# Optimization experiments

Hardware: AMD Instinct MI355X
Metric: run time of the kernel (lower is better)

## Reference

```python
import math
import jax, jax.numpy as jnp
from jax import lax
import numpy as np

D_MODEL = 1024
BATCH = 2
SEQ = 8192
DEPTH = 2

NORM_EPS = 1e-6
MASK_VALUE = -1e30
D_FF = 2816
N_BRANCHES = 4
BRANCH_WIDTH = 512

HG_HEADS = 4
HG_KDIM = 128
HG_VDIM = BRANCH_WIDTH // HG_HEADS
HG_CHUNK = 64

S5_GROUP = 16
S5_GROUPS = BRANCH_WIDTH // S5_GROUP
S5_STATE = 64
S5_DT_MIN = 1e-3
S5_DT_MAX = 1e-1

CONV_CH = BRANCH_WIDTH
CONV_WIDTH = 31

ATT_HEAD_DIM = 128
ATT_CONFIGS = ((128, 1), (512, 4), (2048, 16))
ATT_GROUPS = len(ATT_CONFIGS)
ATT_HEADS_PER_GROUP = BRANCH_WIDTH // ATT_HEAD_DIM
ATT_HEADS = ATT_GROUPS * ATT_HEADS_PER_GROUP
ATT_QBLOCK = 128
ROPE_THETA = 500000.0
ROPE_DIM = ATT_HEAD_DIM // 4

IN_SPLITS = (HG_HEADS * HG_KDIM, HG_HEADS * HG_KDIM, HG_HEADS * HG_VDIM, HG_HEADS * HG_VDIM,
             BRANCH_WIDTH, 2 * CONV_CH, 3 * ATT_HEADS * ATT_HEAD_DIM, N_BRANCHES * D_MODEL)
IN_WIDTH = int(sum(IN_SPLITS))
IN_SPLIT_POINTS = tuple(int(v) for v in np.cumsum(IN_SPLITS)[:-1])


def _rmsnorm(x, gain):
    xf = x.astype(jnp.float32)
    y = xf * lax.rsqrt(jnp.mean(xf * xf, axis=-1, keepdims=True) + NORM_EPS)
    return (y * gain.astype(jnp.float32)).astype(x.dtype)


def _layernorm(x, gain, bias):
    xf = x.astype(jnp.float32)
    xc = xf - jnp.mean(xf, axis=-1, keepdims=True)
    var = jnp.mean(xc * xc, axis=-1, keepdims=True)
    y = xc * lax.rsqrt(var + NORM_EPS) * gain.astype(jnp.float32) + bias.astype(jnp.float32)
    return y.astype(x.dtype)


def _swiglu(x, w_gate, w_up, w_down):
    return (jax.nn.silu(x @ w_gate) * (x @ w_up)) @ w_down


def _hgrn2(q, f, i, g, lb, gnorm):
    f32 = jnp.float32
    Bsz, L, _ = q.shape
    n_chunks = L // HG_CHUNK
    f = f.astype(f32)
    lb = lb.astype(f32)
    qf = jax.nn.silu(q.astype(f32)) * (HG_KDIM ** -0.5)
    kf = (1.0 - lb) * jax.nn.sigmoid(-f)
    logf = jnp.log(lb + (1.0 - lb) * jax.nn.sigmoid(f))

    def heads(t, d):
        return t.reshape(Bsz, n_chunks, HG_CHUNK, HG_HEADS, d).transpose(1, 0, 3, 2, 4)

    qs, ks, gs = heads(qf, HG_KDIM), heads(kf, HG_KDIM), heads(logf, HG_KDIM)
    vs = heads(i.astype(f32), HG_VDIM)
    causal = jnp.tril(jnp.ones((HG_CHUNK, HG_CHUNK), dtype=bool))[:, :, None]

    def chunk_step(state, inp):
        qc, kc, vc, gc = inp
        b = jnp.cumsum(gc, axis=2)
        o_inter = jnp.einsum('bhck,bhkv->bhcv', qc * jnp.exp(b), state)
        rel = b[:, :, :, None, :] - b[:, :, None, :, :]
        decay = jnp.where(causal, jnp.exp(jnp.minimum(rel, 0.0)), 0.0)
        att = jnp.einsum('bhtk,bhsk,bhtsk->bhts', qc, kc, decay)
        o_intra = jnp.einsum('bhts,bhsv->bhtv', att, vc)
        b_last = b[:, :, -1:, :]
        new_state = jnp.exp(b_last[:, :, 0, :])[..., None] * state + jnp.einsum(
            'bhsk,bhsv->bhkv', kc * jnp.exp(b_last - b), vc)
        return new_state, o_inter + o_intra

    s0 = jnp.zeros((Bsz, HG_HEADS, HG_KDIM, HG_VDIM), f32)
    _, o = lax.scan(chunk_step, s0, (qs, ks, vs, gs))
    o = o.transpose(1, 0, 3, 2, 4).reshape(Bsz, L, HG_HEADS, HG_VDIM)
    o = o * lax.rsqrt(jnp.mean(o * o, axis=-1, keepdims=True) + NORM_EPS)
    o = o * gnorm.astype(f32).reshape(HG_HEADS, HG_VDIM)
    o = o.reshape(Bsz, L, HG_HEADS * HG_VDIM) * jax.nn.silu(g.astype(f32))
    return o.astype(q.dtype)


def _s5(u, a_re, a_im, log_dt, b_re, b_im, c_re, c_im, d_skip, w_glu):
    f32 = jnp.float32
    Bsz, L, _ = u.shape
    uf = u.astype(f32)
    a_re = a_re.astype(f32)
    a_im = a_im.astype(f32)
    b_re, b_im, c_re, c_im = (t.astype(f32) for t in (b_re, b_im, c_re, c_im))
    dt = jnp.exp(log_dt.astype(f32))[:, None]
    mag = jnp.exp(a_re * dt)
    ab_re = mag * jnp.cos(a_im * dt)
    ab_im = mag * jnp.sin(a_im * dt)
    den = a_re * a_re + a_im * a_im
    zr = ((ab_re - 1.0) * a_re + ab_im * a_im) / den
    zi = (ab_im * a_re - (ab_re - 1.0) * a_im) / den
    bb_re = zr[..., None] * b_re - zi[..., None] * b_im
    bb_im = zr[..., None] * b_im + zi[..., None] * b_re
    ug = uf.reshape(Bsz, L, S5_GROUPS, S5_GROUP)
    bu_re = jnp.einsum('blgc,gpc->blgp', ug, bb_re)
    bu_im = jnp.einsum('blgc,gpc->blgp', ug, bb_im)
    abar_re = jnp.broadcast_to(ab_re, bu_re.shape)
    abar_im = jnp.broadcast_to(ab_im, bu_im.shape)

    def combine(e1, e2):
        a1r, a1i, b1r, b1i = e1
        a2r, a2i, b2r, b2i = e2
        return (a2r * a1r - a2i * a1i, a2r * a1i + a2i * a1r,
                a2r * b1r - a2i * b1i + b2r, a2r * b1i + a2i * b1r + b2i)

    _, _, xr, xi = lax.associative_scan(combine, (abar_re, abar_im, bu_re, bu_im), axis=1)
    y = jnp.einsum('blgp,gcp->blgc', xr, c_re) - jnp.einsum('blgp,gcp->blgc', xi, c_im)
    y = y.reshape(Bsz, L, BRANCH_WIDTH) + d_skip.astype(f32) * uf
    z = jax.nn.gelu(y)
    za, zg = jnp.split(z @ w_glu.astype(f32), 2, axis=-1)
    return (za * jax.nn.sigmoid(zg)).astype(u.dtype)


def _conformer_conv(u, conv_w, conv_b, ln_g, ln_b):
    a, b = jnp.split(u, 2, axis=-1)
    z = a * jax.nn.sigmoid(b)
    z = lax.conv_general_dilated(
        z, conv_w[:, None, :].astype(z.dtype), window_strides=(1,),
        padding=((CONV_WIDTH - 1, 0),), dimension_numbers=('NWC', 'WIO', 'NWC'),
        feature_group_count=CONV_CH) + conv_b
    z = _layernorm(z, ln_g, ln_b)
    return jax.nn.silu(z)


def _partial_rope(x, positions):
    half = ROPE_DIM // 2
    inv_freq = ROPE_THETA ** (-jnp.arange(half, dtype=jnp.float32) / half)
    ang = positions.astype(jnp.float32)[..., None] * inv_freq
    cos = jnp.cos(ang)[:, :, None, :]
    sin = jnp.sin(ang)[:, :, None, :]
    xr = x[..., :ROPE_DIM].astype(jnp.float32)
    x1, x2 = xr[..., :half], xr[..., half:]
    rot = jnp.concatenate([x1 * cos - x2 * sin, x2 * cos + x1 * sin], axis=-1)
    return jnp.concatenate([rot.astype(x.dtype), x[..., ROPE_DIM:]], axis=-1)


def _strided_window_attention(q, k, v, window, dilation):
    f32 = jnp.float32
    Bsz, L, H, Dh = q.shape
    span = window // dilation
    n_sub = L // dilation
    nb = -(-n_sub // ATT_QBLOCK)
    pad = nb * ATT_QBLOCK - n_sub

    def gather(t):
        t = t.reshape(Bsz, n_sub, dilation, H, Dh).transpose(0, 2, 3, 1, 4)
        t = jnp.pad(t, ((0, 0), (0, 0), (0, 0), (0, pad), (0, 0)))
        return t.reshape(Bsz, dilation, H, nb, ATT_QBLOCK, Dh)

    def with_prev(t):
        prev = jnp.pad(t, ((0, 0), (0, 0), (0, 0), (1, 0), (0, 0), (0, 0)))[:, :, :, :-1]
        return jnp.concatenate([prev, t], axis=4)

    qb = gather(q)
    kk = with_prev(gather(k))
    vv = with_prev(gather(v))
    s = jnp.einsum('brhnqe,brhnke->brhnqk', qb, kk,
                   preferred_element_type=f32) * (Dh ** -0.5)
    qi = jnp.arange(ATT_QBLOCK)[:, None]
    kj = jnp.arange(2 * ATT_QBLOCK)[None, :]
    rel = ATT_QBLOCK + qi - kj
    band = (rel >= 0) & (rel <= span)
    not_first = jnp.arange(nb)[:, None, None] > 0
    valid = band[None] & (not_first | (kj[None] >= ATT_QBLOCK))
    s = jnp.where(valid, s, MASK_VALUE)
    lse = jax.nn.logsumexp(s, axis=-1)
    p = jnp.where(valid, jnp.exp(s - lse[..., None]), 0.0)
    o = jnp.einsum('brhnqk,brhnke->brhnqe', p, vv.astype(f32))
    o = o.reshape(Bsz, dilation, H, nb * ATT_QBLOCK, Dh)[:, :, :, :n_sub]
    o = o.transpose(0, 3, 1, 2, 4).reshape(Bsz, L, H, Dh)
    lse = lse.reshape(Bsz, dilation, H, nb * ATT_QBLOCK)[:, :, :, :n_sub]
    lse = lse.transpose(0, 3, 1, 2).reshape(Bsz, L, H)
    return o, lse


def _dilated_attention(qkv, positions):
    Bsz, L, _ = qkv.shape
    qkv = qkv.reshape(Bsz, L, 3, ATT_HEADS, ATT_HEAD_DIM)
    q = _partial_rope(qkv[:, :, 0], positions)
    k = _partial_rope(qkv[:, :, 1], positions)
    v = qkv[:, :, 2]
    outs, lses = [], []
    for gi, (window, dilation) in enumerate(ATT_CONFIGS):
        sl = slice(gi * ATT_HEADS_PER_GROUP, (gi + 1) * ATT_HEADS_PER_GROUP)
        o, lse = _strided_window_attention(q[:, :, sl], k[:, :, sl], v[:, :, sl], window, dilation)
        outs.append(o)
        lses.append(lse)
    w = jax.nn.softmax(jnp.stack(lses, axis=0), axis=0)
    out = jnp.sum(w[..., None] * jnp.stack(outs, axis=0), axis=0)
    return out.reshape(Bsz, L, ATT_HEADS_PER_GROUP * ATT_HEAD_DIM).astype(qkv.dtype)


def setup_inputs(seed: int = 0) -> dict:
    key = jax.random.key(seed)
    ks = iter(jax.random.split(key, 48))
    f32 = jnp.float32

    def nrm(shape, scale):
        return scale * jax.random.normal(next(ks), shape, f32)

    def gain(shape):
        return 1.0 + nrm(shape, 0.01)

    x = jax.random.normal(next(ks), (BATCH, SEQ, D_MODEL), f32)
    offsets = jax.random.randint(next(ks), (BATCH, 1), 0, 4096)
    positions = (offsets + jnp.arange(SEQ)[None, :]).astype(jnp.int32)
    a_im_base = jnp.pi * jnp.arange(S5_STATE, dtype=f32)
    return {
        'x': x,
        'positions': positions,
        'ffn1_norm': gain((DEPTH, D_MODEL)),
        'ffn1_w_gate': nrm((DEPTH, D_MODEL, D_FF), D_MODEL ** -0.5),
        'ffn1_w_up': nrm((DEPTH, D_MODEL, D_FF), D_MODEL ** -0.5),
        'ffn1_w_down': nrm((DEPTH, D_FF, D_MODEL), D_FF ** -0.5),
        'mix_norm': gain((DEPTH, D_MODEL)),
        'w_in': nrm((DEPTH, D_MODEL, IN_WIDTH), D_MODEL ** -0.5),
        'hg_lb_logits': nrm((DEPTH, HG_HEADS * HG_KDIM), 0.1),
        'hg_gnorm': gain((DEPTH, HG_HEADS * HG_VDIM)),
        's5_a_re': -0.5 + nrm((DEPTH, S5_GROUPS, S5_STATE), 0.01),
        's5_a_im': a_im_base + nrm((DEPTH, S5_GROUPS, S5_STATE), 0.01),
        's5_log_dt': jax.random.uniform(next(ks), (DEPTH, S5_GROUPS), f32,
                                        math.log(S5_DT_MIN), math.log(S5_DT_MAX)),
        's5_b_re': nrm((DEPTH, S5_GROUPS, S5_STATE, S5_GROUP), (2 * S5_GROUP) ** -0.5),
        's5_b_im': nrm((DEPTH, S5_GROUPS, S5_STATE, S5_GROUP), (2 * S5_GROUP) ** -0.5),
        's5_c_re': nrm((DEPTH, S5_GROUPS, S5_GROUP, S5_STATE), (2 * S5_STATE) ** -0.5),
        's5_c_im': nrm((DEPTH, S5_GROUPS, S5_GROUP, S5_STATE), (2 * S5_STATE) ** -0.5),
        's5_d': nrm((DEPTH, BRANCH_WIDTH), 1.0),
        's5_w_glu': nrm((DEPTH, BRANCH_WIDTH, 2 * BRANCH_WIDTH), BRANCH_WIDTH ** -0.5),
# ... rest of the reference not shown
```

## Files before the change

### kernel.hip

```cpp
#include <hip/hip_runtime.h>
#include <hip/hip_cooperative_groups.h>
#include <cstdio>
#include <cstdint>
namespace cg = cooperative_groups;

#define LAS __attribute__((address_space(3)))
typedef unsigned short bf16_t;
typedef short bf16x8 __attribute__((ext_vector_type(8)));
typedef float f32x4 __attribute__((ext_vector_type(4)));
typedef float f32x2 __attribute__((ext_vector_type(2)));
typedef unsigned u32x4 __attribute__((ext_vector_type(4)));
typedef unsigned u32x2 __attribute__((ext_vector_type(2)));

constexpr int BATCH = 2, SEQ = 8192, TOK = BATCH * SEQ, DM = 1024, DFF = 2816, NLAYER = 2, INW = 12288;
constexpr float NORM_EPS = 1e-6f;

__device__ __forceinline__ unsigned f2bf(float f) { unsigned u = __builtin_bit_cast(unsigned, f); return (u + 0x7fffu + ((u >> 16) & 1u)) >> 16; }
__device__ __forceinline__ float bf2f(unsigned b) { return __builtin_bit_cast(float, b << 16); }
__device__ __forceinline__ unsigned pk2(float lo, float hi) { return f2bf(lo) | (f2bf(hi) << 16); }
__device__ __forceinline__ float bflo(unsigned w) { return __builtin_bit_cast(float, w << 16); }
__device__ __forceinline__ float bfhi(unsigned w) { return __builtin_bit_cast(float, w & 0xffff0000u); }
__device__ __forceinline__ float sigm(float x) { return 1.f / (1.f + __expf(-x)); }
__device__ __forceinline__ float siluf(float x) { return x / (1.f + __expf(-x)); }
__device__ __forceinline__ float gelu_tanh(float x) { const float y = 0.7978845608028654f * (x + 0.044715f * x * x * x); const float t = 1.f - 2.f / (1.f + __expf(2.f * y)); return 0.5f * x * (1.f + t); }
__device__ __forceinline__ float wave_sum(float v) {
#pragma unroll
    for (int o = 1; o < 64; o <<= 1) v += __shfl_xor(v, o);
    return v;
}
#define LDS_WAIT() asm volatile("s_waitcnt lgkmcnt(0)" ::: "memory")

namespace pg8 {
#define PG8_LAS __attribute__((address_space(3)))
constexpr int BM = 256, BK = 64, HALF = 128, HTB = HALF * BK * 2  , STAGE_BYTES = 8 * HTB, NXCD = 8, WGM = 8;

__host__ __device__ __forceinline__ int lds_byte(int r, int c) { const int st = (r >> 4) * 2 + (c >> 5), rr = r & 15, cc = c & 31, ob = rr * 64 + cc * 2; return st * 1024 + (ob ^ (((ob >> 9) & 1) << 5)); }
__host__ __device__ __forceinline__ void stage_rc(int b, int& R, int& C) { const int st = b / 1024, sb = b % 1024, swz = sb ^ (((sb >> 9) & 1) << 5); R = (st >> 1) * 16 + swz / 64; C = (st & 1) * 32 + (swz % 64) / 2; }
__host__ __device__ __forceinline__ int perm32(int rho) { const int n = rho >> 4, i = rho & 15; return 8 * (i >> 2) + 4 * n + (i & 3); }

struct Unit { int pm, pn, grp, aux; size_t aoff, boff; };
struct Gemm { const bf16_t* A; const bf16_t* Bt; int lda, ldb, K; };

struct StaticOrder {
    int nM, nN, nwg, G, c, lda, ldb;
    __device__ __forceinline__ void init(int M, int N, int G_, int c_, int lda_, int ldb_) { nM = M / BM; nN = N / BM; nwg = nM * nN; G = G_; c = c_; lda = lda_; ldb = ldb_; }
    __device__ __forceinline__ bool next(int i, Unit& u) const {
        const long L = (long)i * G + c; if (L >= nwg) return false;
        int wgid = (int)L; { const int q = nwg / NXCD, r = nwg % NXCD, xcd = wgid % NXCD, off = wgid / NXCD; wgid = (xcd < r ? xcd * (q + 1) : r * (q + 1) + (xcd - r) * q) + off; }
        const int nig = WGM * nN, gid = wgid / nig, fm = gid * WGM, gsz = (nM - fm) < WGM ? (nM - fm) : WGM;
        u.pm = fm + ((wgid % nig) % gsz); u.pn = (wgid % nig) / gsz; u.grp = 0; u.aux = 0;
        u.aoff = (size_t)u.pm * 256 * lda * 2; u.boff = (size_t)u.pn * 256 * ldb * 2; return true;
    }
    __device__ __forceinline__ void a_ready(const Unit&) const {}
    __device__ __forceinline__ void done(const Unit&) const {}
};
struct BranchOrder {
    StaticOrder so;
    __device__ __forceinline__ void init(int G_, int c_) { so.init(TOK, 1024, G_, c_, 512, 512); }
    __device__ __forceinline__ bool next(int i, Unit& u) const {
        const long L = (long)i * so.G + so.c; if (L >= 1024) return false;
        const int k = (int)(L >> 8); StaticOrder s2 = so; s2.G = 256; s2.c = (int)(L & 255);
        if (!s2.next(0, u)) return false;
        u.grp = k; u.aoff += (size_t)k * TOK * 512 * 2; u.boff += (size_t)k * 1024 * 512 * 2; return true;
    }
    __device__ __forceinline__ void a_ready(const Unit&) const {}
    __device__ __forceinline__ void done(const Unit&) const {}
};
struct S5eOrder {
    int G, c;
    __device__ __forceinline__ bool next(int i, Unit& u) const {
        const long L = (long)i * G + c; if (L >= 64) return false;
        const int g = (int)L >> 1, pm = (int)L & 1; u.pm = pm; u.pn = 0; u.grp = g; u.aux = 0;
        u.aoff = ((size_t)(g * 512 + pm * 256) * 640 + 128) * 2; u.boff = (size_t)g * 256 * 512 * 2; return true;
    }
    __device__ __forceinline__ void a_ready(const Unit&) const {}
    __device__ __forceinline__ void done(const Unit&) const {}
};
struct S5mOrder {
    int G, c;
    __device__ __forceinline__ bool next(int i, Unit& u) const {
        const long L = (long)i * G + c; if (L >= 128) return false;
        const int g = (int)L >> 2, pm = ((int)L >> 1) & 1, pn = (int)L & 1; u.pm = pm; u.pn = pn; u.grp = g; u.aux = 0;
        u.aoff = (size_t)(g * 512 + pm * 256) * 640 * 2; u.boff = (size_t)(g * 512 + pn * 256) * 640 * 2; return true;
    }
    __device__ __forceinline__ void a_ready(const Unit&) const {}
    __device__ __forceinline__ void done(const Unit&) const {}
};

struct VtOrder {
    int gi, idx;
    __device__ __forceinline__ bool next(int i, Unit& u) const {
        if (i > 0 || idx < 0) return false;
        const int sh = 2 * gi, pm = idx & 1, rest = idx >> 1, b = rest >> 5, r5 = rest & 31, pos0 = r5 * 256, res = pos0 >> (13 - sh), idx0 = pos0 & ((8192 >> sh) - 1), tok0 = (idx0 << sh) + res;
        u.pm = pm; u.pn = r5; u.grp = gi | (b << 2); u.aux = pos0;
        u.aoff = (size_t)(3072 + gi * 512 + pm * 256) * 1024 * 2; u.boff = (size_t)(b * SEQ + tok0) * 1024 * 2; return true;
    }
    __device__ __forceinline__ void a_ready(const Unit&) const {}
    __device__ __forceinline__ void done(const Unit&) const {}
};

typedef __bf16 bf16x2_t __attribute__((ext_vector_type(2)));
__device__ __forceinline__ unsigned cvt_pk_bf16(float lo, float hi) { const f32x2 v = {lo, hi}; const bf16x2_t b = __builtin_convertvector(v, bf16x2_t); return __builtin_bit_cast(unsigned, b); }
__device__ __forceinline__ u32x4 pack8(const f32x4& v0, const f32x4& v1) { u32x4 w; w.x = cvt_pk_bf16(v0[0], v0[1]); w.y = cvt_pk_bf16(v0[2], v0[3]); w.z = cvt_pk_bf16(v1[0], v1[1]); w.w = cvt_pk_bf16(v1[2], v1[3]); return w; }

template <int MODE> struct EpiGated {
    static constexpr bool PERM = true, AFTER_DRAIN = false;
    bf16_t* O; int ldo; const float* ssq;
// ... 591 lines not shown
            if (og + 1u == (tg + 1u) * nx) xb_add(&bar[XB_TOPGEN], 1u);
            else XB_SPIN(xb_ld(&bar[XB_TOPGEN]) == tg, bar);
            __builtin_amdgcn_fence(__ATOMIC_ACQUIRE, "agent");
            xb_add(&bar[XB_XGEN(b.x)], 1u);
            asm volatile("s_waitcnt vmcnt(0)" ::: "memory");
        } else {
            XB_SPIN(xb_ld(&bar[XB_XGEN(b.x)]) == gen, bar);
            __builtin_amdgcn_fence(__ATOMIC_ACQUIRE, "agent");
            asm volatile("s_waitcnt vmcnt(0)" ::: "memory");
        }
    }
    __syncthreads();
}

__device__ __forceinline__ float hg_lb(const Ctx& c, int l, int col) {
    if (l == 0) return 0.f;
    const float z0 = INP(c, 8)[col], z1 = INP(c, 8)[512 + col], m = fmaxf(z0, z1), e0 = expf(z0 - m), e1 = expf(z1 - m);
    return e1 / (e0 + e1);
}
__device__ __forceinline__ unsigned short bf1(float x) { return (unsigned short)(pg8::cvt_pk_bf16(x, x) & 0xffffu); }
__device__ __forceinline__ void hg_stage_tile(const bf16_t* src, int row0, int h, LAS bf16_t* dst, int tid) {
#pragma unroll
    for (int i = 0; i < 2; ++i) { const int id = tid + NTHREADS * i, s = id >> 4, cc = id & 15;
        *(LAS u32x4*)(dst + s * 136 + cc * 8) = *(const u32x4*)(src + (size_t)(row0 + s) * 512 + h * 128 + cc * 8); }
}
__device__ __forceinline__ void hg_logf(const LAS bf16_t* fr, float lbv, int k, int rg, LAS float* bL, LAS float* seg, float (&kk)[16]) {
    float run = 0.f;
#pragma unroll
    for (int j = 0; j < 16; ++j) { const int s = rg * 16 + j; const float f = bf2f(fr[s * 136 + k]);
        const float ex = __expf(-f), sg = __builtin_amdgcn_rcpf(1.f + ex);
        const float lf = __logf(lbv + (1.f - lbv) * sg);
        kk[j] = (1.f - lbv) * ex * sg; run += lf; bL[s * 129 + k] = run; }
    seg[rg * 128 + k] = run;
}
__device__ __forceinline__ void hg_load_vT(const bf16_t* hv, int row0, int h, LAS bf16_t* vT, int wave, int lane) {
    u32x4 v[2];
#pragma unroll
    for (int i = 0; i < 2; ++i) v[i] = *(const u32x4*)(hv + (size_t)(row0 + lane) * 512 + h * 128 + (wave + 8 * i) * 8);
#pragma unroll
    for (int i = 0; i < 2; ++i) { const int cc = wave + 8 * i; const unsigned vw[4] = {v[i].x, v[i].y, v[i].z, v[i].w};
#pragma unroll
        for (int e = 0; e < 4; ++e) { vT[(cc * 8 + 2 * e) * 72 + lane] = (bf16_t)(vw[e] & 0xffffu); vT[(cc * 8 + 2 * e + 1) * 72 + lane] = (bf16_t)(vw[e] >> 16); } }
}
constexpr int HG1_KDT = 35072, HG1_VT = 53504, HG1_FR = 71936;
__device__ __forceinline__ void phase_hg1(const Ctx& c, int l) {
    LAS float* bL = (LAS float*)c.lds; LAS float* seg = bL + 64 * 129;
    LAS bf16_t* kdT = (LAS bf16_t*)(c.lds + HG1_KDT); LAS bf16_t* vT = (LAS bf16_t*)(c.lds + HG1_VT); LAS bf16_t* fr = (LAS bf16_t*)(c.lds + HG1_FR);
    const bf16_t* hf = (const bf16_t*)(c.ws + R_HQ) + (size_t)TOK * 512; const bf16_t* hv = hf + (size_t)TOK * 512;
    bf16_t* hst = (bf16_t*)(c.ws + R_HST); float* hgd = (float*)(c.ws + WS_HGD);
    const int k = c.tid & 127, rg = c.tid >> 7, r = c.lane & 15, q = c.lane >> 4;
    for (int unit = c.bid; unit < 1024; unit += c.G) {
        const int b = unit >> 9, n = (unit >> 2) & 127, h = unit & 3, row0 = b * SEQ + n * 64, col = h * 128 + k;
        const float lbv = hg_lb(c, l, col);
        float kk[16];
        hg_stage_tile(hf, row0, h, fr, c.tid);
        hg_load_vT(hv, row0, h, vT, c.wave, c.lane);
        __syncthreads();
        hg_logf(fr, lbv, k, rg, bL, seg, kk);
        __syncthreads();
        float pre = 0.f;
        for (int s = 0; s < rg; ++s) pre += seg[s * 128 + k];
        const float blast = (seg[k] + seg[128 + k]) + (seg[256 + k] + seg[384 + k]);
        unsigned w[8];
#pragma unroll
        for (int j = 0; j < 8; ++j) { const int s = rg * 16 + 2 * j;
            const float b0 = bL[s * 129 + k] + pre, b1 = bL[(s + 1) * 129 + k] + pre;
            w[j] = pg8::cvt_pk_bf16(kk[2 * j] * __expf(blast - b0), kk[2 * j + 1] * __expf(blast - b1)); }
        { LAS u32x4* d = (LAS u32x4*)(kdT + k * 72 + rg * 16); d[0] = (u32x4){w[0], w[1], w[2], w[3]}; d[1] = (u32x4){w[4], w[5], w[6], w[7]}; }
        if (rg == 0) hgd[unit * 128 + k] = __expf(blast);
        __syncthreads();
        f32x4 acc[1][8];
#pragma unroll
        for (int nt = 0; nt < 8; ++nt) acc[0][nt] = (f32x4){0.f, 0.f, 0.f, 0.f};
        wave_mma<1, 8, 2>(acc, vT + (16 * c.wave) * 72, 72, kdT, 72, c.lane);
        bf16_t* dst = hst + (size_t)unit * 16384;
#pragma unroll
        for (int nt = 0; nt < 8; ++nt)
#pragma unroll
            for (int j = 0; j < 4; ++j) dst[(16 * c.wave + 4 * q + j) * 128 + nt * 16 + r] = bf1(acc[0][nt][j]);
        __syncthreads();
    }
}
__device__ __forceinline__ void phase_hg2(const Ctx& c) {
    bf16_t* hst = (bf16_t*)(c.ws + R_HST); const float* hgd = (const float*)(c.ws + WS_HGD);
    for (int idx = c.bid * NTHREADS + c.tid; idx < 65536; idx += c.G * NTHREADS) {
        const int bh = idx >> 13, e2 = idx & 8191, b = bh >> 2, h = bh & 3, kc = (e2 * 2) & 127;
        float s0 = 0.f, s1 = 0.f;
        for (int n0 = 0; n0 < 128; n0 += 16) {
            unsigned u[16]; f32x2 d[16];
#pragma unroll
            for (int i = 0; i < 16; ++i) { const int unit = (b * 128 + n0 + i) * 4 + h; u[i] = ((const unsigned*)(hst + (size_t)unit * 16384))[e2]; d[i] = *(const f32x2*)(hgd + unit * 128 + kc); }
#pragma unroll
            for (int i = 0; i < 16; ++i) { const int unit = (b * 128 + n0 + i) * 4 + h; ((unsigned*)(hst + (size_t)unit * 16384))[e2] = pk2(s0, s1);
                s0 = d[i][0] * s0 + bflo(u[i]); s1 = d[i][1] * s1 + bfhi(u[i]); }
        }
    }
}
constexpr int HG3_QD = 35072, HG3_ST = 52480, HG3_QT = 87296, HG3_KT = 104704, HG3_P = 122112, HG3_VT = 131328;
static_assert(HG3_VT + 128 * 72 * 2 <= LDS_BYTES, "hg3 LDS map");
__device__ __forceinline__ void phase_hg3(const Ctx& c, int l) {
    LAS float* bL = (LAS float*)c.lds; LAS float* seg = bL + 64 * 129;
    LAS bf16_t* qd = (LAS bf16_t*)(c.lds + HG3_QD); LAS bf16_t* ST = (LAS bf16_t*)(c.lds + HG3_ST); LAS bf16_t* qt = (LAS bf16_t*)(c.lds + HG3_QT);
    LAS bf16_t* kt = (LAS bf16_t*)(c.lds + HG3_KT); LAS bf16_t* P = (LAS bf16_t*)(c.lds + HG3_P); LAS bf16_t* vT = (LAS bf16_t*)(c.lds + HG3_VT);
    const bf16_t* hq = (const bf16_t*)(c.ws + R_HQ); const bf16_t* hf = hq + (size_t)TOK * 512; const bf16_t* hv = hf + (size_t)TOK * 512; const bf16_t* hg = hv + (size_t)TOK * 512;
    const bf16_t* hst = (const bf16_t*)(c.ws + R_HST); bf16_t* ya = (bf16_t*)(c.ws + WS_Y);
    const float* gnorm = INP(c, 9) + l * 512;
    const int k = c.tid & 127, rg = c.tid >> 7, r = c.lane & 15, q = c.lane >> 4, w = c.wave;
    for (int unit = c.bid; unit < 1024; unit += c.G) {
        const int b = unit >> 9, n = (unit >> 2) & 127, h = unit & 3, row0 = b * SEQ + n * 64, col = h * 128 + k;
        const float lbv = hg_lb(c, l, col);
        float kk[16];
        hg_stage_tile(hf, row0, h, qt, c.tid);
        hg_stage_tile(hq, row0, h, kt, c.tid);
        hg_load_vT(hv, row0, h, vT, c.wave, c.lane);
#pragma unroll
        for (int i = 0; i < 4; ++i) { const int id = c.tid + NTHREADS * i, v = id >> 4, cc = id & 15;
            *(LAS u32x4*)(ST + v * 136 + cc * 8) = *(const u32x4*)(hst + (size_t)unit * 16384 + v * 128 + cc * 8); }
        __syncthreads();
        hg_logf(qt, lbv, k, rg, bL, seg, kk);
        __syncthreads();
        float pre = 0.f;
        for (int s = 0; s < rg; ++s) pre += seg[s * 128 + k];
        const float bref = bL[31 * 129 + k] + seg[k];
#pragma unroll
        for (int j = 0; j < 16; ++j) { const int s = rg * 16 + j; const float bv = bL[s * 129 + k] + pre;
            const float qf = siluf(bf2f(kt[s * 136 + k])) * 0.08838834764831845f;
            qd[s * 136 + k] = bf1(qf * __expf(bv));
            qt[s * 136 + k] = bf1(qf * __expf(fminf(bv - bref, 80.f)));
            kt[s * 136 + k] = bf1(kk[j] * __expf(fminf(bref - bv, 80.f))); }
        __syncthreads();
        {
            f32x4 a2[1][2] = {{(f32x4){0.f, 0.f, 0.f, 0.f}, (f32x4){0.f, 0.f, 0.f, 0.f}}};
            wave_mma<1, 2, 4>(a2, qt + (16 * (w >> 1)) * 136, 136, kt + (32 * (w & 1)) * 136, 136, c.lane);
#pragma unroll
            for (int nt = 0; nt < 2; ++nt)
#pragma unroll
                for (int j = 0; j < 4; ++j) { const int t = 16 * (w >> 1) + 4 * q + j, s = 32 * (w & 1) + nt * 16 + r; P[t * 72 + s] = bf1(s <= t ? a2[0][nt][j] : 0.f); }
        }
        __syncthreads();
        {
            f32x4 a4[1][4];
#pragma unroll
            for (int nt = 0; nt < 4; ++nt) a4[0][nt] = (f32x4){0.f, 0.f, 0.f, 0.f};
            wave_mma<1, 4, 4>(a4, qd + (16 * (w >> 1)) * 136, 136, ST + (64 * (w & 1)) * 136, 136, c.lane);
            wave_mma<1, 4, 2>(a4, P + (16 * (w >> 1)) * 72, 72, vT + (64 * (w & 1)) * 72, 72, c.lane);
#pragma unroll
            for (int nt = 0; nt < 4; ++nt)
#pragma unroll
                for (int j = 0; j < 4; ++j) bL[(16 * (w >> 1) + 4 * q + j) * 129 + 64 * (w & 1) + nt * 16 + r] = a4[0][nt][j];
        }
        __syncthreads();
        {
            const int t = c.tid >> 3, v0 = (c.tid & 7) * 16; float o[16]; float ss = 0.f;
#pragma unroll
            for (int e = 0; e < 16; ++e) { o[e] = bL[t * 129 + v0 + e]; ss += o[e] * o[e]; }
            ss += __shfl_xor(ss, 1); ss += __shfl_xor(ss, 2); ss += __shfl_xor(ss, 4);
            const float rs = 1.f / sqrtf(ss * (1.f / 128.f) + NORM_EPS);
            const bf16_t* gp = hg + (size_t)(row0 + t) * 512 + h * 128 + v0; const u32x4 g0 = *(const u32x4*)gp, g1 = *(const u32x4*)(gp + 8);
            const unsigned gw[8] = {g0.x, g0.y, g0.z, g0.w, g1.x, g1.y, g1.z, g1.w}; unsigned ow[8];
#pragma unroll
            for (int e = 0; e < 8; ++e) { const float ga = bflo(gw[e]), gb = bfhi(gw[e]);
                ow[e] = pg8::cvt_pk_bf16(o[2 * e] * rs * gnorm[h * 128 + v0 + 2 * e] * siluf(ga), o[2 * e + 1] * rs * gnorm[h * 128 + v0 + 2 * e + 1] * siluf(gb)); }
            bf16_t* yp = ya + (size_t)(row0 + t) * 512 + h * 128 + v0;
            *(u32x4*)yp = (u32x4){ow[0], ow[1], ow[2], ow[3]}; *(u32x4*)(yp + 8) = (u32x4){ow[4], ow[5], ow[6], ow[7]};
        }
        __syncthreads();
    }
}

__device__ __forceinline__ void phase_s5scan(const Ctx& c) {
    const int idx = c.bid * NTHREADS + c.tid;
    if (idx >= 4096) return;
    const int b = idx >> 11, g = (idx >> 6) & 31, p = idx & 63;
    const float* a32 = (const float*)(c.ws + WS_A32) + (g * 64 + p) * 2; const float ar = a32[0], ai = a32[1];
    bf16_t* s5A = (bf16_t*)(c.ws + R_S5A); const float* E = (const float*)(c.ws + WS_S5E);
    float xr = 0.f, xi = 0.f;
    for (int n0 = 0; n0 < 256; n0 += 32) {
        float er[32], ei[32];
#pragma unroll
        for (int i = 0; i < 32; ++i) { const size_t row = (size_t)g * 512 + b * 256 + n0 + i; er[i] = E[row * 128 + p]; ei[i] = E[row * 128 + 64 + p]; }
#pragma unroll
        for (int i = 0; i < 32; ++i) { const size_t row = (size_t)g * 512 + b * 256 + n0 + i; s5A[row * 640 + p] = (bf16_t)f2bf(xr); s5A[row * 640 + 64 + p] = (bf16_t)f2bf(xi);
            const float nr = ar * xr - ai * xi + er[i], ni = ar * xi + ai * xr + ei[i]; xr = nr; xi = ni; }
    }
}

constexpr int AT_VT = 256 * 136 * 2, AT_P = AT_VT + 128 * 264 * 2, AT_RS = AT_P + 8 * 16 * 72 * 2;
static_assert(AT_RS + 256 * 4 <= XB_LDS_OFF, "attention LDS map");
__device__ __forceinline__ void phase_attn(const Ctx& c, const float* ssq) {
    LAS bf16_t* Ks = (LAS bf16_t*)c.lds; LAS bf16_t* Vts = (LAS bf16_t*)(c.lds + AT_VT); LAS bf16_t* Pw = (LAS bf16_t*)(c.lds + AT_P) + c.wave * (16 * 72); LAS float* rsL = (LAS float*)(c.lds + AT_RS);
    bf16_t* qkv = (bf16_t*)(c.ws + R_QKV); float* lse = (float*)(c.ws + WS_LSE);
    const int r = c.lane & 15, q4 = c.lane >> 4, w = c.wave;
    for (int unit = c.bid; unit < 1536; unit += c.G) {
        const int bh = unit >> 6, pos0 = (unit & 63) * 128, b = bh / 12, h = bh % 12, sh = 2 * (h >> 2), res = pos0 >> (13 - sh), i0 = pos0 & ((8192 >> sh) - 1);
        bf16_t* qb = qkv + (size_t)bh * SEQ * 128; const bf16_t* kb = qkv + QKV_WHICH + (size_t)bh * SEQ * 128; const bf16_t* vb = qkv + 2 * QKV_WHICH + (size_t)bh * SEQ * 128;
        bf16x8 qf[4];
#pragma unroll
        for (int kk = 0; kk < 4; ++kk) qf[kk] = *(const bf16x8*)(qb + (size_t)(pos0 + 16 * w + r) * 128 + kk * 32 + q4 * 8);
        {
            u32x4 kv[8], vv[8];
#pragma unroll
            for (int i = 0; i < 8; ++i) { const int id = c.tid + NTHREADS * i; kv[i] = *(const u32x4*)(kb + ((long)pos0 - 128 + (id >> 4)) * 128 + (id & 15) * 8); }
#pragma unroll
            for (int i = 0; i < 8; ++i) { const int id = c.tid + NTHREADS * i; vv[i] = *(const u32x4*)(vb + (long)(id >> 5) * SEQ + pos0 - 128 + (id & 31) * 8); }
#pragma unroll
            for (int i = 0; i < 8; ++i) { const int id = c.tid + NTHREADS * i; *(LAS u32x4*)(Ks + (id >> 4) * 136 + (id & 15) * 8) = kv[i]; }
#pragma unroll
            for (int i = 0; i < 8; ++i) { const int id = c.tid + NTHREADS * i; *(LAS u32x4*)(Vts + (id >> 5) * 264 + (id & 31) * 8) = vv[i]; }
            if (c.tid < 256) { const int j = i0 - 128 + c.tid; rsL[c.tid] = j >= 0 ? rsqrtf(ssq[b * SEQ + (j << sh) + res] * (1.f / DM) + NORM_EPS) : 0.f; }
        }
        __syncthreads();
        f32x4 s[16];
#pragma unroll
        for (int nt = 0; nt < 16; ++nt) s[nt] = (f32x4){0.f, 0.f, 0.f, 0.f};
#pragma unroll
        for (int kk = 0; kk < 4; ++kk)
#pragma unroll
            for (int nt = 0; nt < 16; ++nt) { const bf16x8 kf = *(const LAS bf16x8*)(Ks + (nt * 16 + r) * 136 + kk * 32 + q4 * 8); s[nt] = __builtin_amdgcn_mfma_f32_16x16x32_bf16(qf[kk], kf, s[nt], 0, 0, 0); }
        float mx[4];
#pragma unroll
        for (int j = 0; j < 4; ++j) { const int qi = 16 * w + 4 * q4 + j; float m = -1e30f;
#pragma unroll
            for (int nt = 0; nt < 16; ++nt) { const int kk = nt * 16 + r; const bool ok = (kk >= qi) && (kk <= qi + 128) && (i0 > 0 || kk >= 128); const float v = ok ? s[nt][j] : -1e30f; s[nt][j] = v; m = fmaxf(m, v); }
            m = fmaxf(m, __shfl_xor(m, 1)); m = fmaxf(m, __shfl_xor(m, 2)); m = fmaxf(m, __shfl_xor(m, 4)); m = fmaxf(m, __shfl_xor(m, 8)); mx[j] = m; }
        float ls[4] = {0.f, 0.f, 0.f, 0.f};
        f32x4 o[8];
#pragma unroll
        for (int dt = 0; dt < 8; ++dt) o[dt] = (f32x4){0.f, 0.f, 0.f, 0.f};
#pragma unroll
        for (int kq = 0; kq < 4; ++kq) {
#pragma unroll
            for (int n4 = 0; n4 < 4; ++n4) { const int nt = 4 * kq + n4; const float rk = rsL[nt * 16 + r];
#pragma unroll
                for (int j = 0; j < 4; ++j) { const float p = __expf(s[nt][j] - mx[j]); ls[j] += p; Pw[(4 * q4 + j) * 72 + n4 * 16 + r] = (bf16_t)(pg8::cvt_pk_bf16(p * rk, 0.f) & 0xffffu); } }
            asm volatile("s_waitcnt lgkmcnt(0)" ::: "memory");
#pragma unroll
            for (int k2 = 0; k2 < 2; ++k2) { const bf16x8 pf = *(const LAS bf16x8*)(Pw + r * 72 + k2 * 32 + q4 * 8);
#pragma unroll
                for (int dt = 0; dt < 8; ++dt) { const bf16x8 vf = *(const LAS bf16x8*)(Vts + (dt * 16 + r) * 264 + kq * 64 + k2 * 32 + q4 * 8); o[dt] = __builtin_amdgcn_mfma_f32_16x16x32_bf16(pf, vf, o[dt], 0, 0, 0); } }
            asm volatile("s_waitcnt lgkmcnt(0)" ::: "memory");
        }
#pragma unroll
        for (int j = 0; j < 4; ++j) { float l = ls[j]; l += __shfl_xor(l, 1); l += __shfl_xor(l, 2); l += __shfl_xor(l, 4); l += __shfl_xor(l, 8);
            const int row = pos0 + 16 * w + 4 * q4 + j; if (r == 0) lse[(size_t)bh * SEQ + row] = mx[j] + __logf(l);
            const float inv = 1.f / l;
#pragma unroll
            for (int dt = 0; dt < 8; ++dt) qb[(size_t)row * 128 + dt * 16 + r] = (bf16_t)(pg8::cvt_pk_bf16(o[dt][j] * inv, 0.f) & 0xffffu); }
        __syncthreads();
    }
}
__device__ __forceinline__ void phase_attn_merge(const Ctx& c) {
    const bf16_t* qkv = (const bf16_t*)(c.ws + R_QKV); const float* lse = (const float*)(c.ws + WS_LSE); bf16_t* yd = (bf16_t*)(c.ws + WS_Y) + (size_t)3 * TOK * 512;
    for (int id = c.bid * NTHREADS + c.tid; id < TOK * 64; id += c.G * NTHREADS) {
        const int row = id >> 6, hp = (id >> 4) & 3, cc = id & 15, b = row >> 13, t = row & 8191;
        float lw[3]; u32x4 ov[3];
#pragma unroll
        for (int g = 0; g < 3; ++g) { const int bh = b * 12 + g * 4 + hp, sh = 2 * g, pos = ((t & ((1 << sh) - 1)) << (13 - sh)) + (t >> sh);
            lw[g] = lse[(size_t)bh * SEQ + pos]; ov[g] = *(const u32x4*)(qkv + ((size_t)bh * SEQ + pos) * 128 + cc * 8); }
        const float m = fmaxf(lw[0], fmaxf(lw[1], lw[2])); float e[3], s = 0.f;
#pragma unroll
        for (int g = 0; g < 3; ++g) { e[g] = __expf(lw[g] - m); s += e[g]; }
        const float inv = 1.f / s; float o[8];
#pragma unroll
        for (int i = 0; i < 8; ++i) o[i] = 0.f;
#pragma unroll
        for (int g = 0; g < 3; ++g) { const float wg = e[g] * inv; const unsigned vw[4] = {ov[g].x, ov[g].y, ov[g].z, ov[g].w};
#pragma unroll
            for (int i = 0; i < 4; ++i) { o[2 * i] += wg * bflo(vw[i]); o[2 * i + 1] += wg * bfhi(vw[i]); } }
        *(u32x4*)(yd + (size_t)row * 512 + hp * 128 + cc * 8) = (u32x4){pk2(o[0], o[1]), pk2(o[2], o[3]), pk2(o[4], o[5]), pk2(o[6], o[7])};
    }
}

#ifndef MK_REP
#define MK_REP -1
#endif
constexpr int PH_PER_LAYER = 15, PH_SEQ = PH_PER_LAYER + (MK_REP >= 0 ? 1 : 0), N_PHASES = NLAYER * PH_SEQ + 1;
#ifndef MK_MASK
#define MK_MASK 0xFFFFF
#endif
#ifndef MK_CG_SYNC
#define MK_CG_SYNC 0
#endif
#ifndef MK_SPLIT
#define MK_SPLIT 0
#endif

template <class Epi> __device__ __forceinline__ void run_gemm(const Ctx& c, const bf16_t* A, int lda, const bf16_t* Bt, int ldb, int K, int N, const Epi& E) {
    pg8::Gemm g{A, Bt, lda, ldb, K}; pg8::StaticOrder S; S.init(TOK, N, c.G, c.bid, lda, ldb);
    int t_ = c.tid; asm volatile("" : "+v"(t_));
    pg8::gemm_phase<Epi, pg8::StaticOrder, true, true>(c.lds, g, S, E, t_);
}

__global__ void __launch_bounds__(NTHREADS, 2) hgpm_fwd(Args args) {
    extern __shared__ __attribute__((aligned(16))) unsigned char lds_raw[];
    Ctx c; c.lds = (LAS unsigned char*)lds_raw; c.G = gridDim.x; c.bid = blockIdx.x; c.in = args.in;
    volatile LAS unsigned* xb_st = (volatile LAS unsigned*)(c.lds + XB_LDS_OFF);
    if (threadIdx.x < 4) xb_st[threadIdx.x] = 0u;
    __syncthreads();
    XcdBarrier bar = xcd_barrier_post((unsigned*)(args.ws + WS_CTL), xb_st);

    for (int ph = args.ph_lo; ph < args.ph_hi; ++ph) {
        const int l = ph / PH_SEQ, pi_ = ph % PH_SEQ, p = (MK_REP >= 0 && pi_ > MK_REP) ? pi_ - 1 : pi_;
        { int t_ = threadIdx.x; asm volatile("" : "+v"(t_)); c.tid = t_; c.lane = t_ & 63; c.wave = __builtin_amdgcn_readfirstlane(t_ >> 6); }
        { int z_ = 0; asm volatile("" : "+s"(z_)); c.zo = z_; c.ws = args.ws + z_; c.out = args.out + z_; }
        unsigned char* ws = c.ws;
        bf16_t* XN = (bf16_t*)(ws + WS_XN); bf16_t* Y = (bf16_t*)(ws + WS_Y); bf16_t* MERGED = (bf16_t*)(ws + WS_MERGED); bf16_t* Z = MERGED;
        bf16_t* HBUF = (bf16_t*)(ws + R_HBUF); bf16_t* BALL = (bf16_t*)(ws + R_BALL); bf16_t* S5A = (bf16_t*)(ws + R_S5A);
        float* SSQ = (float*)(ws + WS_SSQ);
        float* ssq_b = SSQ + (size_t)(3 * l) * TOK; float* ssq_c = ssq_b + TOK; float* ssq_d = ssq_c + TOK;
        const float* ssq_a = (l == 0) ? SSQ + (size_t)6 * TOK : SSQ + (size_t)(3 * l - 1) * TOK;
        if (ph == N_PHASES - 1) { phase_final_norm(c, c.out, INP(c, 29), SSQ + (size_t)(3 * NLAYER - 1) * TOK); }
        else switch (p) {
        case 0: phase_wprep(c, l); if (l == 0) phase_norm_in(c, INP(c, 0), XN, SSQ + (size_t)6 * TOK); break;
        case 1: run_gemm(c, XN, DM, (const bf16_t*)(ws + W_GU1), DM, DM, 2 * DFF, pg8::EpiGated<0>{HBUF, DFF, ssq_a}); break;
        case 13: run_gemm(c, XN, DM, (const bf16_t*)(ws + W_GU2), DM, DM, 2 * DFF, pg8::EpiGated<0>{HBUF, DFF, ssq_c}); break;
        case 2: run_gemm(c, HBUF, DFF, (const bf16_t*)(ws + W_D1), DFF, DFF, DM, pg8::EpiResid{l == 0 ? INP(c, 0) : c.out, c.out, 0.5f, XN, ssq_b}); break;
        case 14: run_gemm(c, HBUF, DFF, (const bf16_t*)(ws + W_D2), DFF, DFF, DM, pg8::EpiResid{c.out, c.out, 0.5f, XN, ssq_d}); break;
        case 3: run_gemm(c, XN, DM, (const bf16_t*)(ws + W_C1), DM, DM, 3584, pg8::EpiC1{(bf16_t*)(ws + R_HQ), S5A, (bf16_t*)(ws + R_CONV), ssq_b}); break;
        case 4: { pg8::Gemm g{S5A, (const bf16_t*)(ws + W_S5E), 640, 512, 512}; pg8::S5eOrder S{c.G, c.bid};
                  pg8::gemm_phase<pg8::EpiS5e, pg8::S5eOrder, true, true>(c.lds, g, S, pg8::EpiS5e{(float*)(ws + WS_S5E)}, c.tid);
                  phase_hg1(c, l); phase_conv(c, l); } break;
        case 5: phase_hg2(c); phase_s5scan(c); break;
        case 6: { pg8::Gemm g{S5A, (const bf16_t*)(ws + W_S5M), 640, 640, 640}; pg8::S5mOrder S{c.G, c.bid};
                  pg8::gemm_phase<pg8::EpiS5m, pg8::S5mOrder, true, true>(c.lds, g, S, pg8::EpiS5m{S5A, INP(c, 17) + l * 512, Z}, c.tid);
                  phase_hg3(c, l); } break;
        case 7: run_gemm(c, Z, 512, (const bf16_t*)(ws + W_GLU), 512, 512, 1024, pg8::EpiGated<1>{Y + (size_t)TOK * 512, 512, nullptr});
                run_gemm(c, XN, DM, (const bf16_t*)(ws + W_C2), DM, DM, 3072, pg8::EpiQK{(bf16_t*)(ws + R_QKV), ssq_b, (const f32x2*)(ws + WS_ROPE)});
                for (int pass = 0; pass < 2; ++pass) {
                    const int gi = pass == 0 ? (c.bid >> 7) : 2, idx = pass == 0 ? (c.bid & 127) : (c.bid < 128 ? c.bid : -1);
                    pg8::Gemm g{(const bf16_t*)(ws + W_C2), XN, DM, DM << (2 * gi), DM}; pg8::VtOrder S{gi, idx};
                    int t_ = c.tid; asm volatile("" : "+v"(t_));
                    pg8::gemm_phase<pg8::EpiVt, pg8::VtOrder, true, true>(c.lds, g, S, pg8::EpiVt{(bf16_t*)(ws + R_QKV) + 2 * QKV_WHICH}, t_); }
                break;
        case 8: phase_attn(c, ssq_b); break;
        case 9: phase_attn_merge(c); break;
        case 10: { pg8::Gemm g{Y, (const bf16_t*)(ws + W_BR), 512, 512, 512}; pg8::BranchOrder S; S.init(c.G, c.bid);
                   pg8::gemm_phase<pg8::EpiBranch, pg8::BranchOrder, true, true>(c.lds, g, S, pg8::EpiBranch{BALL}, c.tid); } break;
        case 11: run_gemm(c, XN, DM, (const bf16_t*)(ws + W_GATE), DM, DM, 4096, pg8::EpiGateMerge{BALL, MERGED, ssq_b}); break;
        case 12: run_gemm(c, MERGED, DM, (const bf16_t*)(ws + W_OUT), DM, DM, DM, pg8::EpiResid{c.out, c.out, 1.0f, XN, ssq_c}); break;
        }
        if (ph + 1 < args.ph_hi) {
#if MK_CG_SYNC
            __syncthreads(); cg::this_grid().sync();
#else
            xcd_barrier(bar);
#endif
        }
    }
}

extern "C" void kernel_launch(void* const* d_in, const int* in_sizes, int n_in, void* d_out, int out_size, void* d_ws, size_t ws_size, hipStream_t stream) {
    static int grid = 0;
    if (grid == 0) {
        if (n_in != 30 || in_sizes[0] != TOK * DM || out_size != TOK * DM || ws_size < WS_END) {
            fprintf(stderr, "kernel_launch: unexpected problem: n_in %d, in0 %d, out %d, ws %zu (need %zu)\n", n_in, n_in > 0 ? in_sizes[0] : -1, out_size, ws_size, (size_t)WS_END); grid = -1; return; }
        int dev = 0, cus = 0, per_cu = 0;
        if (hipGetDevice(&dev) != hipSuccess || hipDeviceGetAttribute(&cus, hipDeviceAttributeMultiprocessorCount, dev) != hipSuccess) { fprintf(stderr, "kernel_launch: device query failed\n"); grid = -1; return; }
        if (hipFuncSetAttribute((const void*)hgpm_fwd, hipFuncAttributeMaxDynamicSharedMemorySize, LDS_BYTES) != hipSuccess) { fprintf(stderr, "kernel_launch: hipFuncSetAttribute failed\n"); grid = -1; return; }
        if (hipOccupancyMaxActiveBlocksPerMultiprocessor(&per_cu, (const void*)hgpm_fwd, NTHREADS, LDS_BYTES) != hipSuccess || per_cu < 1) { fprintf(stderr, "kernel_launch: occupancy query says %d blocks per CU\n", per_cu); (void)hipGetLastError(); grid = -1; return; }
        grid = cus * 1;
    }
    if (grid < 0) return;
    (void)hipMemsetAsync((char*)d_ws + WS_CTL, 0, 1 * MiB, stream);
    Args a{};
    for (int i = 0; i < 30; ++i) a.in[i] = (const float*)d_in[i];
    a.out = (float*)d_out; a.ws = (unsigned char*)d_ws;
#if MK_SPLIT
    for (int ph = 0; ph < N_PHASES; ++ph) { a.ph_lo = ph; a.ph_hi = ph + 1; hipLaunchKernelGGL(hgpm_fwd, dim3(grid), dim3(NTHREADS), LDS_BYTES, stream, a); }
#else
    a.ph_lo = 0; a.ph_hi = N_PHASES;
    void* kargs[] = {&a};
    const hipError_t e = hipLaunchCooperativeKernel((const void*)hgpm_fwd, dim3(grid), dim3(NTHREADS), kargs, LDS_BYTES, stream);
    if (e != hipSuccess) fprintf(stderr, "kernel_launch: cooperative launch failed: %s (grid %d)\n", hipGetErrorString(e), grid);
#endif
}
```

Before: 3.241 ms.

## Use fast reciprocal, ping-pong HGRN2 state scan, and move GLU GEMM after V projection

Sigmoid, SiLU and GELU now use the hardware approximate reciprocal instead of a full division. The HGRN2 inter-chunk state scan writes its prefix states into a separate buffer (the conv region) instead of overwriting in place, and it loads 32 chunks per batch rather than 16 to expose more memory parallelism. The S5 GLU GEMM is moved after the QK and V projections in phase 7 and uses a static block order that keeps the first 128 blocks out. The attention phase also gains an optional dry-run duplicate pass, disabled by default, that writes to scratch space for timing.

```diff
diff --git a/kernel.hip b/kernel.hip
--- a/kernel.hip
+++ b/kernel.hip
@@ -20,9 +20,9 @@
 __device__ __forceinline__ unsigned pk2(float lo, float hi) { return f2bf(lo) | (f2bf(hi) << 16); }
 __device__ __forceinline__ float bflo(unsigned w) { return __builtin_bit_cast(float, w << 16); }
 __device__ __forceinline__ float bfhi(unsigned w) { return __builtin_bit_cast(float, w & 0xffff0000u); }
-__device__ __forceinline__ float sigm(float x) { return 1.f / (1.f + __expf(-x)); }
-__device__ __forceinline__ float siluf(float x) { return x / (1.f + __expf(-x)); }
-__device__ __forceinline__ float gelu_tanh(float x) { const float y = 0.7978845608028654f * (x + 0.044715f * x * x * x); const float t = 1.f - 2.f / (1.f + __expf(2.f * y)); return 0.5f * x * (1.f + t); }
+__device__ __forceinline__ float sigm(float x) { return __builtin_amdgcn_rcpf(1.f + __expf(-x)); }
+__device__ __forceinline__ float siluf(float x) { return x * __builtin_amdgcn_rcpf(1.f + __expf(-x)); }
+__device__ __forceinline__ float gelu_tanh(float x) { const float y = 0.7978845608028654f * (x + 0.044715f * x * x * x); const float t = 1.f - 2.f * __builtin_amdgcn_rcpf(1.f + __expf(2.f * y)); return 0.5f * x * (1.f + t); }
 __device__ __forceinline__ float wave_sum(float v) {
 #pragma unroll
     for (int o = 1; o < 64; o <<= 1) v += __shfl_xor(v, o);
@@ -780,16 +780,16 @@
     }
 }
 __device__ __forceinline__ void phase_hg2(const Ctx& c) {
-    bf16_t* hst = (bf16_t*)(c.ws + R_HST); const float* hgd = (const float*)(c.ws + WS_HGD);
+    const bf16_t* hst = (const bf16_t*)(c.ws + R_HST); bf16_t* hss = (bf16_t*)(c.ws + R_CONV); const float* hgd = (const float*)(c.ws + WS_HGD);
     for (int idx = c.bid * NTHREADS + c.tid; idx < 65536; idx += c.G * NTHREADS) {
         const int bh = idx >> 13, e2 = idx & 8191, b = bh >> 2, h = bh & 3, kc = (e2 * 2) & 127;
         float s0 = 0.f, s1 = 0.f;
-        for (int n0 = 0; n0 < 128; n0 += 16) {
-            unsigned u[16]; f32x2 d[16];
-#pragma unroll
-            for (int i = 0; i < 16; ++i) { const int unit = (b * 128 + n0 + i) * 4 + h; u[i] = ((const unsigned*)(hst + (size_t)unit * 16384))[e2]; d[i] = *(const f32x2*)(hgd + unit * 128 + kc); }
-#pragma unroll
-            for (int i = 0; i < 16; ++i) { const int unit = (b * 128 + n0 + i) * 4 + h; ((unsigned*)(hst + (size_t)unit * 16384))[e2] = pk2(s0, s1);
+        for (int n0 = 0; n0 < 128; n0 += 32) {
+            unsigned u[32]; f32x2 d[32];
+#pragma unroll
+            for (int i = 0; i < 32; ++i) { const int unit = (b * 128 + n0 + i) * 4 + h; u[i] = ((const unsigned*)(hst + (size_t)unit * 16384))[e2]; d[i] = *(const f32x2*)(hgd + unit * 128 + kc); }
+#pragma unroll
+            for (int i = 0; i < 32; ++i) { const int unit = (b * 128 + n0 + i) * 4 + h; ((unsigned*)(hss + (size_t)unit * 16384))[e2] = pk2(s0, s1);
                 s0 = d[i][0] * s0 + bflo(u[i]); s1 = d[i][1] * s1 + bfhi(u[i]); }
         }
     }
@@ -801,7 +801,7 @@
     LAS bf16_t* qd = (LAS bf16_t*)(c.lds + HG3_QD); LAS bf16_t* ST = (LAS bf16_t*)(c.lds + HG3_ST); LAS bf16_t* qt = (LAS bf16_t*)(c.lds + HG3_QT);
     LAS bf16_t* kt = (LAS bf16_t*)(c.lds + HG3_KT); LAS bf16_t* P = (LAS bf16_t*)(c.lds + HG3_P); LAS bf16_t* vT = (LAS bf16_t*)(c.lds + HG3_VT);
     const bf16_t* hq = (const bf16_t*)(c.ws + R_HQ); const bf16_t* hf = hq + (size_t)TOK * 512; const bf16_t* hv = hf + (size_t)TOK * 512; const bf16_t* hg = hv + (size_t)TOK * 512;
-    const bf16_t* hst = (const bf16_t*)(c.ws + R_HST); bf16_t* ya = (bf16_t*)(c.ws + WS_Y);
+    const bf16_t* hst = (const bf16_t*)(c.ws + R_CONV); bf16_t* ya = (bf16_t*)(c.ws + WS_Y);
     const float* gnorm = INP(c, 9) + l * 512;
     const int k = c.tid & 127, rg = c.tid >> 7, r = c.lane & 15, q = c.lane >> 4, w = c.wave;
     for (int unit = c.bid; unit < 1024; unit += c.G) {
@@ -885,13 +885,13 @@
 
 constexpr int AT_VT = 256 * 136 * 2, AT_P = AT_VT + 128 * 264 * 2, AT_RS = AT_P + 8 * 16 * 72 * 2;
 static_assert(AT_RS + 256 * 4 <= XB_LDS_OFF, "attention LDS map");
-__device__ __forceinline__ void phase_attn(const Ctx& c, const float* ssq) {
+__device__ __forceinline__ void phase_attn(const Ctx& c, const float* ssq, bool dry) {
     LAS bf16_t* Ks = (LAS bf16_t*)c.lds; LAS bf16_t* Vts = (LAS bf16_t*)(c.lds + AT_VT); LAS bf16_t* Pw = (LAS bf16_t*)(c.lds + AT_P) + c.wave * (16 * 72); LAS float* rsL = (LAS float*)(c.lds + AT_RS);
     bf16_t* qkv = (bf16_t*)(c.ws + R_QKV); float* lse = (float*)(c.ws + WS_LSE);
     const int r = c.lane & 15, q4 = c.lane >> 4, w = c.wave;
     for (int unit = c.bid; unit < 1536; unit += c.G) {
         const int bh = unit >> 6, pos0 = (unit & 63) * 128, b = bh / 12, h = bh % 12, sh = 2 * (h >> 2), res = pos0 >> (13 - sh), i0 = pos0 & ((8192 >> sh) - 1);
-        bf16_t* qb = qkv + (size_t)bh * SEQ * 128; const bf16_t* kb = qkv + QKV_WHICH + (size_t)bh * SEQ * 128; const bf16_t* vb = qkv + 2 * QKV_WHICH + (size_t)bh * SEQ * 128;
+        const bf16_t* qb = qkv + (size_t)bh * SEQ * 128; bf16_t* ob = dry ? (bf16_t*)(c.ws + WS_MERGED) + (size_t)(bh & 7) * SEQ * 128 : qkv + (size_t)bh * SEQ * 128; float* lso = dry ? (float*)(c.ws + WS_MERGED + 24 * MiB) : lse; const bf16_t* kb = qkv + QKV_WHICH + (size_t)bh * SEQ * 128; const bf16_t* vb = qkv + 2 * QKV_WHICH + (size_t)bh * SEQ * 128;
         bf16x8 qf[4];
 #pragma unroll
         for (int kk = 0; kk < 4; ++kk) qf[kk] = *(const bf16x8*)(qb + (size_t)(pos0 + 16 * w + r) * 128 + kk * 32 + q4 * 8);
@@ -940,10 +940,10 @@
         }
 #pragma unroll
         for (int j = 0; j < 4; ++j) { float l = ls[j]; l += __shfl_xor(l, 1); l += __shfl_xor(l, 2); l += __shfl_xor(l, 4); l += __shfl_xor(l, 8);
-            const int row = pos0 + 16 * w + 4 * q4 + j; if (r == 0) lse[(size_t)bh * SEQ + row] = mx[j] + __logf(l);
+            const int row = pos0 + 16 * w + 4 * q4 + j; if (r == 0) lso[(size_t)bh * SEQ + row] = mx[j] + __logf(l);
             const float inv = 1.f / l;
 #pragma unroll
-            for (int dt = 0; dt < 8; ++dt) qb[(size_t)row * 128 + dt * 16 + r] = (bf16_t)(pg8::cvt_pk_bf16(o[dt][j] * inv, 0.f) & 0xffffu); }
+            for (int dt = 0; dt < 8; ++dt) ob[(size_t)row * 128 + dt * 16 + r] = (bf16_t)(pg8::cvt_pk_bf16(o[dt][j] * inv, 0.f) & 0xffffu); }
         __syncthreads();
     }
 }
@@ -969,6 +969,9 @@
     }
 }
 
+#ifndef MK_REP_ATT
+#define MK_REP_ATT 0
+#endif
 #ifndef MK_REP
 #define MK_REP -1
 #endif
@@ -1022,15 +1025,22 @@
         case 6: { pg8::Gemm g{S5A, (const bf16_t*)(ws + W_S5M), 640, 640, 640}; pg8::S5mOrder S{c.G, c.bid};
                   pg8::gemm_phase<pg8::EpiS5m, pg8::S5mOrder, true, true>(c.lds, g, S, pg8::EpiS5m{S5A, INP(c, 17) + l * 512, Z}, c.tid);
                   phase_hg3(c, l); } break;
-        case 7: run_gemm(c, Z, 512, (const bf16_t*)(ws + W_GLU), 512, 512, 1024, pg8::EpiGated<1>{Y + (size_t)TOK * 512, 512, nullptr});
+        case 7:
                 run_gemm(c, XN, DM, (const bf16_t*)(ws + W_C2), DM, DM, 3072, pg8::EpiQK{(bf16_t*)(ws + R_QKV), ssq_b, (const f32x2*)(ws + WS_ROPE)});
                 for (int pass = 0; pass < 2; ++pass) {
                     const int gi = pass == 0 ? (c.bid >> 7) : 2, idx = pass == 0 ? (c.bid & 127) : (c.bid < 128 ? c.bid : -1);
                     pg8::Gemm g{(const bf16_t*)(ws + W_C2), XN, DM, DM << (2 * gi), DM}; pg8::VtOrder S{gi, idx};
                     int t_ = c.tid; asm volatile("" : "+v"(t_));
                     pg8::gemm_phase<pg8::EpiVt, pg8::VtOrder, true, true>(c.lds, g, S, pg8::EpiVt{(bf16_t*)(ws + R_QKV) + 2 * QKV_WHICH}, t_); }
+                { pg8::Gemm g{Z, (const bf16_t*)(ws + W_GLU), 512, 512, 512}; pg8::StaticOrder S; S.init(TOK, 1024, 128, c.bid >= 128 ? c.bid - 128 : 256, 512, 512);
+                  int t_ = c.tid; asm volatile("" : "+v"(t_));
+                  pg8::gemm_phase<pg8::EpiGated<1>, pg8::StaticOrder, true, true>(c.lds, g, S, pg8::EpiGated<1>{Y + (size_t)TOK * 512, 512, nullptr}, t_); }
                 break;
-        case 8: phase_attn(c, ssq_b); break;
+        case 8:
+#if MK_REP_ATT
+                phase_attn(c, ssq_b, true);
+#endif
+                phase_attn(c, ssq_b, false); break;
         case 9: phase_attn_merge(c); break;
         case 10: { pg8::Gemm g{Y, (const bf16_t*)(ws + W_BR), 512, 512, 512}; pg8::BranchOrder S; S.init(c.G, c.bid);
                    pg8::gemm_phase<pg8::EpiBranch, pg8::BranchOrder, true, true>(c.lds, g, S, pg8::EpiBranch{BALL}, c.tid); } break;
```

New measurement: 3.081 ms. 1.05x faster.
